# Optimization experiments

Hardware: AMD Instinct MI355X
Metric: run time of the kernel (lower is better)

The kernel has to match this reference:

```python
import jax, jax.numpy as jnp
from jax import lax

D_MODEL = 1024
BATCH = 4
SEQ = 4096
DEPTH = 2

GRID_W = 64
CTX_LEN = 256
EPS = 1e-6
ROPE_BASE = 10000.0

CONV_CH = 256
CONV_K = 31
RET_HEADS = 4
RET_DK = 64
RET_DV = 64
RET_CHUNK = 64
MLA_HEADS = 8
MLA_Q_RANK = 256
MLA_KV_RANK = 128
MLA_NOPE = 64
MLA_ROPE = 32
MLA_V = 64
D_MIX = CONV_CH + RET_HEADS * RET_DV + MLA_HEADS * MLA_V
PROJ_SIZES = (2 * CONV_CH, RET_HEADS * RET_DK, RET_HEADS * RET_DK, RET_HEADS * RET_DV, RET_HEADS * RET_DV,
              MLA_Q_RANK, MLA_KV_RANK, MLA_ROPE)
D_IN = 2 * CONV_CH + 2 * RET_HEADS * RET_DK + 2 * RET_HEADS * RET_DV + MLA_Q_RANK + MLA_KV_RANK + MLA_ROPE
D_FF = ((8 * D_MODEL // 3 + 255) // 256) * 256
ATTN_BLOCK = 128


def rmsnorm(x, g):
    xf = x.astype(jnp.float32)
    y = xf * lax.rsqrt(jnp.mean(xf * xf, axis=-1, keepdims=True) + EPS)
    return (y * g.astype(jnp.float32)).astype(x.dtype)


def layernorm(x, g, b):
    xf = x.astype(jnp.float32)
    mu = jnp.mean(xf, axis=-1, keepdims=True)
    var = jnp.mean(jnp.square(xf - mu), axis=-1, keepdims=True)
    y = (xf - mu) * lax.rsqrt(var + EPS)
    return (y * g.astype(jnp.float32) + b.astype(jnp.float32)).astype(x.dtype)


def modulate(h, shift, scale):
    return h * (1.0 + scale[:, None, :]) + shift[:, None, :]


def _rotate_half_axis(x, pos):
    f = x.shape[-1] // 2
    inv = ROPE_BASE ** (-jnp.arange(f, dtype=jnp.float32) / f)
    ang = pos.astype(jnp.float32)[:, None] * inv[None, :]
    cos = jnp.cos(ang)[None, :, None, :]
    sin = jnp.sin(ang)[None, :, None, :]
    xf = x.astype(jnp.float32)
    x1, x2 = xf[..., :f], xf[..., f:]
    return jnp.concatenate([x1 * cos - x2 * sin, x1 * sin + x2 * cos], axis=-1).astype(x.dtype)


def rope_2d(x, row, col):
    h = x.shape[-1] // 2
    return jnp.concatenate([_rotate_half_axis(x[..., :h], row), _rotate_half_axis(x[..., h:], col)], axis=-1)


def split_proj(p):
    B, T, _ = p.shape
    parts = []
    off = 0
    for s in PROJ_SIZES:
        parts.append(p[..., off:off + s])
        off += s
    a, q, k, v, g, cq, ckv, kr = parts
    q = q.reshape(B, T, RET_HEADS, RET_DK)
    k = k.reshape(B, T, RET_HEADS, RET_DK) * (RET_DK ** -0.5)
    v = v.reshape(B, T, RET_HEADS, RET_DV)
    return a, q, k, v, g, cq, ckv, kr


def conv_module(a, w_dw, b_dw, ln_g, ln_b):
    u, gt = jnp.split(a, 2, axis=-1)
    y = u * jax.nn.sigmoid(gt)
    y = lax.conv_general_dilated(y, w_dw[:, None, :], window_strides=(1,),
                                 padding=[(CONV_K // 2, CONV_K // 2)],
                                 dimension_numbers=('NWC', 'WIO', 'NWC'),
                                 feature_group_count=CONV_CH) + b_dw
    return jax.nn.silu(layernorm(y, ln_g, ln_b))


def retention_dir(q, k, v, log_g, s0, strict):
    B, T, H, DK = q.shape
    DV = v.shape[-1]
    C = RET_CHUNK
    N = T // C

    def chunks(t):
        return t.astype(jnp.float32).reshape(B, N, C, H, t.shape[-1]).transpose(1, 0, 3, 2, 4)

    qc, kc, vc = chunks(q), chunks(k), chunks(v)
    lg = log_g.astype(jnp.float32)[:, None]
    idx = jnp.arange(C, dtype=jnp.float32)
    diff = idx[:, None] - idx[None, :]
    mask = (diff > 0) if strict else (diff >= 0)
    dmat = jnp.where(mask[None], jnp.exp(lg[:, :, None] * jnp.maximum(diff, 0.0)[None]), 0.0)
    xi = jnp.exp(lg * (idx + 1.0))[:, :, None]
    zeta = jnp.exp(lg * (C - 1.0 - idx))[:, :, None]
    g_chunk = jnp.exp(lg * C)[:, :, None]

    def step(s, inp):
        qi, ki, vi = inp
        inner = jnp.einsum('bhcd,bhmd->bhcm', qi, ki) * dmat
        o = jnp.einsum('bhcm,bhmv->bhcv', inner, vi) + jnp.einsum('bhcd,bhdv->bhcv', qi, s) * xi
        s = s * g_chunk + jnp.einsum('bhmd,bhmv->bhdv', ki * zeta, vi)
        return s, o

    s, o = lax.scan(step, s0, (qc, kc, vc))
    o = o.transpose(1, 0, 3, 2, 4).reshape(B, T, H, DV)
    return o, s


def retention_bidir(q, k, v, log_g, s_fwd, s_bwd):
    o_f, sf = retention_dir(q, k, v, log_g[0], s_fwd, False)
    o_b, sb = retention_dir(q[:, ::-1], k[:, ::-1], v[:, ::-1], log_g[1], s_bwd, True)
    return o_f + o_b[:, ::-1], sf, sb


def retention_final_states(k, v, log_g):
    T = k.shape[1]
    pos = jnp.arange(T, dtype=jnp.float32)
    lg = log_g.astype(jnp.float32)
    wf = jnp.exp(lg[0][None, :] * (T - 1.0 - pos)[:, None])
    wb = jnp.exp(lg[1][None, :] * pos[:, None])
    kf = k.astype(jnp.float32)
    vf = v.astype(jnp.float32)
    sf = jnp.einsum('bthd,th,bthv->bhdv', kf, wf, vf)
    sb = jnp.einsum('bthd,th,bthv->bhdv', kf, wb, vf)
    return sf, sb


def head_groupnorm(o, g):
    B, T, H, DV = o.shape
    mu = jnp.mean(o, axis=-1, keepdims=True)
    var = jnp.mean(jnp.square(o - mu), axis=-1, keepdims=True)
    y = ((o - mu) * lax.rsqrt(var + EPS)).reshape(B, T, H * DV)
    return y * g.astype(jnp.float32)


def mla_q(cq, q_norm_g, w_uq, row, col):
    B, T, _ = cq.shape
    q = (rmsnorm(cq, q_norm_g) @ w_uq).reshape(B, T, MLA_HEADS, MLA_NOPE + MLA_ROPE)
    q_nope, q_rope = q[..., :MLA_NOPE], q[..., MLA_NOPE:]
    if row is not None:
        q_rope = rope_2d(q_rope, row, col)
    return jnp.concatenate([q_nope, q_rope], axis=-1)


def mla_kv(ckv, kr, kv_norm_g, w_ukv, row, col):
    B, T, _ = ckv.shape
    kv = (rmsnorm(ckv, kv_norm_g) @ w_ukv).reshape(B, T, MLA_HEADS, MLA_NOPE + MLA_V)
    k_nope, v = kv[..., :MLA_NOPE], kv[..., MLA_NOPE:]
    kr = kr[:, :, None, :]
    if row is not None:
        kr = rope_2d(kr, row, col)
    k = jnp.concatenate([k_nope, jnp.broadcast_to(kr, (B, T, MLA_HEADS, MLA_ROPE))], axis=-1)
    return k, v


def block_attention(q, k, v):
    B, T, H, dq = q.shape
    dv = v.shape[-1]
    nb = T // ATTN_BLOCK
    scale = dq ** -0.5
    qb = q.reshape(B, nb, ATTN_BLOCK, H, dq).transpose(1, 0, 2, 3, 4)

    def one(qi):
        s = jnp.einsum('bqhd,bkhd->bhqk', qi, k).astype(jnp.float32) * scale
        p = jax.nn.softmax(s, axis=-1).astype(v.dtype)
        return jnp.einsum('bhqk,bkhd->bqhd', p, v)

    o = lax.map(one, qb)
    return o.transpose(1, 0, 2, 3, 4).reshape(B, T, H * dv)


def mixer_out(a, o_ret, g, att, conv_w, conv_b, conv_ln_g, conv_ln_b, ret_gn_g, w_out):
    y_conv = conv_module(a, conv_w, conv_b, conv_ln_g, conv_ln_b)
    y_ret = head_groupnorm(o_ret, ret_gn_g).astype(g.dtype) * jax.nn.silu(g)
    return jnp.concatenate([y_conv, y_ret, att], axis=-1) @ w_out


def swiglu(h, w1, w2):
    u, gt = jnp.split(h @ w1, 2, axis=-1)
    return (jax.nn.silu(gt) * u) @ w2


def setup_inputs(seed: int = 0) -> dict:
    key = jax.random.key(seed)
    ks = iter(jax.random.split(key, 32))
    L = DEPTH

    def nrm(shape, scale):
        return jax.random.normal(next(ks), shape, jnp.float32) * scale

    def gain(n):
        return 1.0 + nrm((L, n), 0.02)

    base = jnp.log1p(-jnp.power(2.0, -5.0 - jnp.arange(RET_HEADS, dtype=jnp.float32)))
    return {
        "x": nrm((BATCH, SEQ, D_MODEL), 1.0),
        "c": nrm((BATCH, D_MODEL), 1.0),
        "ctx": nrm((BATCH, CTX_LEN, D_MODEL), 1.0),
        "c_ctx": nrm((D_MODEL,), 1.0),
        "mod_w": nrm((L, D_MODEL, 6 * D_MODEL), 0.5 * D_MODEL ** -0.5),
        "mod_b": nrm((L, 6 * D_MODEL), 0.02),
        "pre1_g": gain(D_MODEL),
        "post1_g": gain(D_MODEL),
        "pre2_g": gain(D_MODEL),
        "post2_g": gain(D_MODEL),
        "w_in": nrm((L, D_MODEL, D_IN), D_MODEL ** -0.5),
        "conv_w": nrm((L, CONV_K, CONV_CH), CONV_K ** -0.5),
        "conv_b": nrm((L, CONV_CH), 0.02),
        "conv_ln_g": gain(CONV_CH),
        "conv_ln_b": nrm((L, CONV_CH), 0.02),
        "ret_log_decay": base[None, None, :] * jnp.exp(nrm((L, 2, RET_HEADS), 0.1)),
        "ret_gn_g": gain(RET_HEADS * RET_DV),
        "mla_q_norm_g": gain(MLA_Q_RANK),
        "mla_w_uq": nrm((L, MLA_Q_RANK, MLA_HEADS * (MLA_NOPE + MLA_ROPE)), MLA_Q_RANK ** -0.5),
        "mla_kv_norm_g": gain(MLA_KV_RANK),
        "mla_w_ukv": nrm((L, MLA_KV_RANK, MLA_HEADS * (MLA_NOPE + MLA_V)), MLA_KV_RANK ** -0.5),
        "w_out": nrm((L, D_MIX, D_MODEL), D_MIX ** -0.5),
        "ffn_w_in": nrm((L, D_MODEL, 2 * D_FF), D_MODEL ** -0.5),
        "ffn_w_out": nrm((L, D_FF, D_MODEL), D_FF ** -0.5),
    }


def reference(x, c, ctx, c_ctx, mod_w, mod_b, pre1_g, post1_g, pre2_g, post2_g, w_in, conv_w, conv_b,
              conv_ln_g, conv_ln_b, ret_log_decay, ret_gn_g, mla_q_norm_g, mla_w_uq, mla_kv_norm_g, mla_w_ukv,
              w_out, ffn_w_in, ffn_w_out):
    B, T, _ = x.shape
    ROWS = T // GRID_W
    row = jnp.repeat(jnp.arange(ROWS, dtype=jnp.int32), GRID_W)
    col = jnp.tile(jnp.arange(GRID_W, dtype=jnp.int32), ROWS)
    xc = ctx
    for l in range(DEPTH):
        last = l == DEPTH - 1
        sh1, sc1, g1, sh2, sc2, g2 = jnp.split(jax.nn.silu(c) @ mod_w[l] + mod_b[l], 6, axis=-1)
        csh1, csc1, cg1, csh2, csc2, cg2 = jnp.split(jax.nn.silu(c_ctx)[None] @ mod_w[l] + mod_b[l], 6, axis=-1)

        pl = modulate(rmsnorm(x, pre1_g[l]), sh1, sc1) @ w_in[l]
        pc = modulate(rmsnorm(xc, pre1_g[l]), csh1, csc1) @ w_in[l]
        aL, qL, kL, vL, gL, cqL, ckvL, krL = split_proj(pl)
        aC, qC, kC, vC, gC, cqC, ckvC, krC = split_proj(pc)

        lgd = ret_log_decay[l]
        if last:
            sf, sb = retention_final_states(kC, vC, lgd)
        else:
            zeros = jnp.zeros((B, RET_HEADS, RET_DK, RET_DV), jnp.float32)
            oC_ret, sf, sb = retention_bidir(qC, kC, vC, lgd, zeros, zeros)
        oL_ret, _, _ = retention_bidir(rope_2d(qL, row, col), rope_2d(kL, row, col), vL, lgd, sf, sb)

        kmC, vmC = mla_kv(ckvC, krC, mla_kv_norm_g[l], mla_w_ukv[l], None, None)
        kmL, vmL = mla_kv(ckvL, krL, mla_kv_norm_g[l], mla_w_ukv[l], row, col)
        qmL = mla_q(cqL, mla_q_norm_g[l], mla_w_uq[l], row, col)
        attL = block_attention(qmL, jnp.concatenate([kmC, kmL], axis=1), jnp.concatenate([vmC, vmL], axis=1))

        yL = mixer_out(aL, oL_ret, gL, attL, conv_w[l], conv_b[l], conv_ln_g[l], conv_ln_b[l], ret_gn_g[l], w_out[l])
        x = x + g1[:, None, :] * rmsnorm(yL, post1_g[l])
        if not last:
            qmC = mla_q(cqC, mla_q_norm_g[l], mla_w_uq[l], None, None)
            attC = block_attention(qmC, kmC, vmC)
            yC = mixer_out(aC, oC_ret, gC, attC, conv_w[l], conv_b[l], conv_ln_g[l], conv_ln_b[l], ret_gn_g[l], w_out[l])
            xc = xc + cg1[:, None, :] * rmsnorm(yC, post1_g[l])

        hL = swiglu(modulate(rmsnorm(x, pre2_g[l]), sh2, sc2), ffn_w_in[l], ffn_w_out[l])
        x = x + g2[:, None, :] * rmsnorm(hL, post2_g[l])
        if not last:
            hC = swiglu(modulate(rmsnorm(xc, pre2_g[l]), csh2, csc2), ffn_w_in[l], ffn_w_out[l])
            xc = xc + cg2[:, None, :] * rmsnorm(hC, post2_g[l])
    return x
```

## Files before the change

### kernel.hip

```cpp
#include <hip/hip_runtime.h>
#include <hip/hip_cooperative_groups.h>
#include <stdint.h>
#include <cstdio>
namespace cg = cooperative_groups;

typedef unsigned short bf16_t;
typedef __attribute__((ext_vector_type(8))) short bf16x8;
typedef __attribute__((ext_vector_type(16))) float f32x16;
typedef __attribute__((ext_vector_type(4))) unsigned u32x4;

#define DEV __device__ __forceinline__
#define MFMA(a, b, c) __builtin_amdgcn_mfma_f32_32x32x16_bf16((a), (b), (c), 0, 0, 0)

constexpr int DM = 1024;
constexpr int NB = 4;
constexpr int SEQ = 4096;
constexpr int CTXL = 256;
constexpr int NL = NB * SEQ;
constexpr int NC = NB * CTXL;
constexpr int MR = NL + NC;
constexpr int DIN = 1952;
constexpr int PST = 2048;
constexpr int DFF = 2816;
constexpr int SKV = CTXL + SEQ;
// ... 154 lines not shown
    COMPUTE(0)
    __builtin_amdgcn_s_setprio(0);
    __builtin_amdgcn_sched_barrier(0);
    LWRITE(x, 1)
    __syncthreads();
    if (kt + 3 < nk) { GLOAD(x, (kt + 3) * 64) }
    __builtin_amdgcn_sched_barrier(0);
    __builtin_amdgcn_s_setprio(1);
    COMPUTE(1)
    __builtin_amdgcn_s_setprio(0);
    __builtin_amdgcn_sched_barrier(0);
    if (kt + 2 < nk) { LWRITE(y, 0) }
    __syncthreads();
  }
#undef GLOAD
#undef LWRITE
#undef COMPUTE
#undef FRAG
#undef MM
}

DEV void store4(bf16_t* dst, float a, float b, float c, float d) {
  uint2 v;
  v.x = cvtpk(a, b);
  v.y = cvtpk(c, d);
  *(uint2*)dst = v;
}

DEV void epi_plain(f32x16 (&acc)[2][2], bf16_t* C, int ldc, int m0, int n0, unsigned char* smem) {
  const int tid = otid(), lane = tid & 63, w = tid >> 6;
  const int wm = w & 1, wn = w >> 1, r = lane & 31, hh = lane >> 5;
#pragma unroll
  for (int ni = 0; ni < 2; ni++)
#pragma unroll
    for (int mi = 0; mi < 2; mi++) {
      unsigned char* dst = smem + (wm * 64 + mi * 32 + r) * 272 + (wn * 64 + ni * 32 + 4 * hh) * 2;
#pragma unroll
      for (int q = 0; q < 4; q++) {
        uint2 v;
        v.x = cvtpk(acc[ni][mi][4 * q], acc[ni][mi][4 * q + 1]);
        v.y = cvtpk(acc[ni][mi][4 * q + 2], acc[ni][mi][4 * q + 3]);
        *(uint2*)(dst + 16 * q) = v;
      }
    }
  __syncthreads();
#pragma unroll
  for (int i = 0; i < 8; i++) {
    const int idx = tid + 256 * i;
    const int row = idx >> 4, ch = idx & 15;
    const uint4 v = *(const uint4*)(smem + row * 272 + ch * 16);
    *(uint4*)(C + (size_t)(m0 + row) * ldc + n0 + ch * 8) = v;
  }
  __syncthreads();
}

DEV void epi_swiglu(f32x16 (&acc)[2][2], bf16_t* Act, int m0, int n0, unsigned char* smem) {
  const int tid = otid(), lane = tid & 63, w = tid >> 6;
  const int wm = w & 1, wn = w >> 1, r = lane & 31, hh = lane >> 5;
#pragma unroll
  for (int mi = 0; mi < 2; mi++) {
    unsigned char* dst = smem + (wm * 64 + mi * 32 + r) * 144 + (wn * 32 + 4 * hh) * 2;
#pragma unroll
    for (int q = 0; q < 4; q++) {
      float o[4];
#pragma unroll
      for (int e = 0; e < 4; e++) o[e] = siluf(acc[1][mi][4 * q + e]) * acc[0][mi][4 * q + e];
      uint2 v;
      v.x = cvtpk(o[0], o[1]);
      v.y = cvtpk(o[2], o[3]);
      *(uint2*)(dst + 16 * q) = v;
    }
  }
  __syncthreads();
#pragma unroll
  for (int i = 0; i < 4; i++) {
    const int idx = tid + 256 * i;
    const int row = idx >> 3, ch = idx & 7;
    const uint4 v = *(const uint4*)(smem + row * 144 + ch * 16);
    *(uint4*)(Act + (size_t)(m0 + row) * DFF + (n0 >> 1) + ch * 8) = v;
  }
  __syncthreads();
}

DEV void epi_win(const Params& p, int l, f32x16 (&acc)[2][2], int m0, int n0) {
  const int lane = otid() & 63, w = otid() >> 6;
  const int wm = w & 1, wn = w >> 1, r = lane & 31, hh = lane >> 5;
  bf16_t* P = (bf16_t*)(p.ws + OFF_P);
  bf16_t* KTF = (bf16_t*)(p.ws + OFF_KTF);
  bf16_t* KTB = (bf16_t*)(p.ws + OFF_KTB);
  bf16_t* VRT = (bf16_t*)(p.ws + OFF_VRT);
  const float2* tab16 = (const float2*)(p.ws + OFF_TAB16);
  const float2* tab8 = (const float2*)(p.ws + OFF_TAB8);
  const float* lgd = p.ret_log_decay + l * 8;
#pragma unroll
  for (int ni = 0; ni < 2; ni++)
#pragma unroll
    for (int mi = 0; mi < 2; mi++) {
      const int nt0 = n0 + wn * 64 + ni * 32;
      if (nt0 >= DIN) continue;
      const int m = m0 + wm * 64 + mi * 32 + r;
      const bool lat = m < NL;
      const int t = m & 4095;
      f32x16 v = acc[ni][mi];
      bool storeP = true;
      if (nt0 >= 512 && nt0 < 1024) {
        if (lat) {
          const int pos = ((nt0 >> 5) & 1) ? (t & 63) : (t >> 6);
#pragma unroll
          for (int rg = 0; rg < 8; rg++) {
            const int i = (rg & 3) + 8 * (rg >> 2) + 4 * hh;
            const float2 cs = tab16[pos * 16 + i];
            const float x1 = v[rg], x2 = v[rg + 8];
            v[rg] = x1 * cs.x - x2 * cs.y;
            v[rg + 8] = x1 * cs.y + x2 * cs.x;
          }
        }
        if (nt0 >= 768) {
#pragma unroll
          for (int i = 0; i < 16; i++) v[i] *= 0.125f;
          const int hk = (nt0 - 768) >> 6;
          const float lf = lgd[hk], lb = lgd[4 + hk];
          const int j = m & 63;
          const float wf = __expf(lf * (float)(63 - j)), wb = __expf(lb * (float)j);
          const int dk0 = nt0 - 768;
#pragma unroll
          for (int rg = 0; rg < 16; rg += 2) {
            const unsigned uf = cvtpk(v[rg] * wf, v[rg + 1] * wf);
            const unsigned ub = cvtpk(v[rg] * wb, v[rg + 1] * wb);
            const size_t o0 = (size_t)(dk0 + nloc(rg, hh)) * MR + m;
            KTF[o0] = (bf16_t)(uf & 0xffff);
            KTF[o0 + MR] = (bf16_t)(uf >> 16);
            KTB[o0] = (bf16_t)(ub & 0xffff);
            KTB[o0 + MR] = (bf16_t)(ub >> 16);
          }
        }
      } else if (nt0 >= 1024 && nt0 < 1280) {
        storeP = false;
        const int dv0 = nt0 - 1024;
#pragma unroll
        for (int rg = 0; rg < 16; rg += 2) {
          const unsigned u = cvtpk(v[rg], v[rg + 1]);
          const size_t o0 = (size_t)(dv0 + nloc(rg, hh)) * MR + m;
          VRT[o0] = (bf16_t)(u & 0xffff);
          VRT[o0 + MR] = (bf16_t)(u >> 16);
        }
      } else if (nt0 == 1920) {
        if (lat) {
#pragma unroll
          for (int g = 0; g < 2; g++) {
            const int pos = g ? (t & 63) : (t >> 6);
#pragma unroll
            for (int e = 0; e < 4; e++) {
              const int rg = 8 * g + e;
              const float2 cs = tab8[pos * 8 + e + 4 * hh];
              const float x1 = v[rg], x2 = v[rg + 4];
              v[rg] = x1 * cs.x - x2 * cs.y;
              v[rg + 4] = x1 * cs.y + x2 * cs.x;
            }
          }
        }
      }
      if (storeP) {
        bf16_t* dst = P + (size_t)m * PST + nt0 + 4 * hh;
#pragma unroll
        for (int q = 0; q < 4; q++) store4(dst + 8 * q, v[4 * q], v[4 * q + 1], v[4 * q + 2], v[4 * q + 3]);
      }
    }
}

DEV void row_scales(const bf16_t* A, int lda, int K, int m0, unsigned char* smem, float& rs0, float& rs1) {
  const int tid = otid(), lane = tid & 63, w = tid >> 6;
  const int wm = w & 1, r = lane & 31;
  const int row = tid >> 1, half = tid & 1;
  const uint4* ptr = (const uint4*)(A + (size_t)(m0 + row) * lda + half * (K / 2));
  float ss = 0.f;
  for (int i = 0; i < K / 16; i++) {
    const uint4 u = ptr[i];
    float a;
    a = bflo(u.x); ss += a * a; a = bfhi(u.x); ss += a * a;
    a = bflo(u.y); ss += a * a; a = bfhi(u.y); ss += a * a;
    a = bflo(u.z); ss += a * a; a = bfhi(u.z); ss += a * a;
    a = bflo(u.w); ss += a * a; a = bfhi(u.w); ss += a * a;
  }
  ss += __shfl_xor(ss, 1);
  float* sf = (float*)smem;
  if (half == 0) sf[row] = rsqrtf(ss / (float)K + EPSF);
  __syncthreads();
  rs0 = sf[wm * 64 + r];
  rs1 = sf[wm * 64 + 32 + r];
  __syncthreads();
}

DEV void mla_q_tile(const Params& p, int mt, int nt, unsigned char* smem) {
  const int lane = otid() & 63, w = otid() >> 6;
  const int wm = w & 1, wn = w >> 1, r = lane & 31, hh = lane >> 5;
  const bf16_t* P = (const bf16_t*)(p.ws + OFF_P);
  const int m0 = mt * 128, n0 = nt * 128;
  float rs[2];
  row_scales(P + 1536, PST, 256, m0, smem, rs[0], rs[1]);
  f32x16 acc[2][2];
  gemm_main(P + 1536, PST, (const bf16_t*)(p.ws + WT_UQ), 256, 4, m0, n0, smem, acc);
  const float2* tab8 = (const float2*)(p.ws + OFF_TAB8);
  bf16_t* QM = (bf16_t*)(p.ws + OFF_QM);
  bf16_t* QC = (bf16_t*)(p.ws + OFF_QC);
  const float qscale = 0.10206207261596575f * 1.4426950408889634f;
#pragma unroll
  for (int ni = 0; ni < 2; ni++)
#pragma unroll
    for (int mi = 0; mi < 2; mi++) {
      const int hq = nt, off = wn * 64 + ni * 32;
      if (off >= 96) continue;
      const int m = m0 + wm * 64 + mi * 32 + r;
      const bool lat = m < NL;
      const int t = m & 4095;
      f32x16 v = acc[ni][mi];
      const float sc = rs[mi] * qscale;
#pragma unroll
      for (int i = 0; i < 16; i++) v[i] *= sc;
      if (off == 64 && lat) {
#pragma unroll
        for (int g = 0; g < 2; g++) {
          const int pos = g ? (t & 63) : (t >> 6);
#pragma unroll
          for (int e = 0; e < 4; e++) {
            const int rg = 8 * g + e;
            const float2 cs = tab8[pos * 8 + e + 4 * hh];
            const float x1 = v[rg], x2 = v[rg + 4];
            v[rg] = x1 * cs.x - x2 * cs.y;
            v[rg + 4] = x1 * cs.y + x2 * cs.x;
          }
        }
      }
      bf16_t* dst;
      if (lat) {
        const int b = m >> 12;
        dst = QM + ((size_t)(b * 8 + hq) * SEQ + t) * 96 + off + 4 * hh;
      } else {
        const int mc = m - NL;
        const int b = mc >> 8, s = mc & 255;
        dst = QC + ((size_t)(b * 8 + hq) * CTXL + s) * 96 + off + 4 * hh;
      }
#pragma unroll
      for (int q = 0; q < 4; q++) store4(dst + 8 * q, v[4 * q], v[4 * q + 1], v[4 * q + 2], v[4 * q + 3]);
    }
}

DEV void mla_kv_tile(const Params& p, int mt, int nt, unsigned char* smem) {
  const int tid = otid(), lane = tid & 63, w = tid >> 6;
  const int wm = w & 1, wn = w >> 1, r = lane & 31, hh = lane >> 5;
  const bf16_t* P = (const bf16_t*)(p.ws + OFF_P);
// ... 169 lines not shown
        u.x = cvtpk(S[mt][qt][o + 0], S[mt][qt][o + 1]);
        u.y = cvtpk(S[mt][qt][o + 2], S[mt][qt][o + 3]);
        u.z = cvtpk(S[mt][qt][o + 4], S[mt][qt][o + 5]);
        u.w = cvtpk(S[mt][qt][o + 6], S[mt][qt][o + 7]);
        pf[qt][ks] = __builtin_bit_cast(bf16x8, u);
      }
    }
#pragma unroll
    for (int ks = 0; ks < 4; ks++) {
      const int ch = ((2 * ks + hh) ^ rsw) << 4;
      const bf16x8 v0 = *(const bf16x8*)(Vl + r * 128 + ch);
      const bf16x8 v1 = *(const bf16x8*)(Vl + (32 + r) * 128 + ch);
#pragma unroll
      for (int qt = 0; qt < QT; qt++) {
        O[0][qt] = MFMA(v0, pf[qt][ks], O[0][qt]);
        O[1][qt] = MFMA(v1, pf[qt][ks], O[1][qt]);
      }
    }
    if (kt + 1 < ntiles) {
      unsigned char* nb = smem + (cur ^ 1) * 21504;
      *(uint4*)(nb + kwo0) = rk0;
      *(uint4*)(nb + kwo1) = rk1;
      *(uint4*)(nb + kwo2) = rk2;
      *(uint4*)(nb + 13312 + vwo) = rv0;
      *(uint4*)(nb + 13312 + vwo + 4096) = rv1;
    }
    __syncthreads();
  }
#pragma unroll
  for (int qt = 0; qt < QT; qt++) {
    const float lt = lrow[qt] + __shfl_xor(lrow[qt], 32);
    const float inv = 1.f / lt;
    const int qi = qw0 + qt * 32 + r;
    const int m = isctx ? (NL + b * CTXL + qi) : (b * SEQ + qi);
#pragma unroll
    for (int dvt = 0; dvt < 2; dvt++) {
      bf16_t* dst = CAT + (size_t)m * DM + 512 + hq * 64 + dvt * 32 + 4 * hh;
#pragma unroll
      for (int q = 0; q < 4; q++)
        store4(dst + 8 * q, O[dvt][qt][4 * q] * inv, O[dvt][qt][4 * q + 1] * inv, O[dvt][qt][4 * q + 2] * inv,
               O[dvt][qt][4 * q + 3] * inv);
    }
  }
}

DEV int chunk_rowbase(int b, int cidx) { return cidx < 4 ? NL + b * CTXL + cidx * 64 : b * SEQ + (cidx - 4) * 64; }

DEV void ret_local_task(const Params& p, int b, int cidx, int h) {
  const int lane = otid() & 63, w = otid() >> 6;
  const int r = lane & 31, hh = lane >> 5;
  const int dvh = w & 1, dkh = w >> 1;
  const int rowbase = chunk_rowbase(b, cidx);
  const bf16_t* VRT = (const bf16_t*)(p.ws + OFF_VRT);
  const bf16_t* KTF = (const bf16_t*)(p.ws + OFF_KTF);
  const bf16_t* KTB = (const bf16_t*)(p.ws + OFF_KTB);
  float* UB = (float*)(p.ws + OFF_UBUF);
  const bf16_t* arow = VRT + (size_t)(h * 64 + dvh * 32 + r) * MR + rowbase + 8 * hh;
  const size_t boff = (size_t)(h * 64 + dkh * 32 + r) * MR + rowbase + 8 * hh;
  bf16x8 va[4], kf[4], kb[4];
#pragma unroll
  for (int s = 0; s < 4; s++) {
    va[s] = *(const bf16x8*)(arow + 16 * s);
    kf[s] = *(const bf16x8*)(KTF + boff + 16 * s);
    kb[s] = *(const bf16x8*)(KTB + boff + 16 * s);
  }
  f32x16 uf, ub;
  zero16(uf);
  zero16(ub);
#pragma unroll
  for (int s = 0; s < 4; s++) {
    uf = MFMA(va[s], kf[s], uf);
    ub = MFMA(va[s], kb[s], ub);
  }
#pragma unroll
  for (int dir = 0; dir < 2; dir++) {
    float* Up = UB + ((((size_t)dir * 4 + b) * 4 + h) * 68 + cidx) * 4096 + (dvh * 32) * 64 + dkh * 32 + r;
#pragma unroll
    for (int rg = 0; rg < 16; rg++) Up[nloc(rg, hh) * 64] = dir == 0 ? uf[rg] : ub[rg];
  }
}

DEV void ret_scan_elem(const Params& p, int l) {
  const int gid = blockIdx.x * 256 + otid();
  const float* UB = (const float*)(p.ws + OFF_UBUF);
  bf16_t* ST = (bf16_t*)(p.ws + OFF_ST);
  for (int idx = gid; idx < 32 * 4096; idx += gridDim.x * 256) {
    const int e = idx & 4095, dbh = idx >> 12;
    const int dir = dbh >> 4, h = dbh & 3;
    const float g64 = __expf(p.ret_log_decay[l * 8 + dir * 4 + h] * 64.f);
    const float* Up = UB + (size_t)dbh * 68 * 4096 + e;
    bf16_t* Sp = ST + (size_t)dbh * 68 * 4096 + e;
    float S = 0.f;
    if (dir == 0) {
#pragma unroll 17
      for (int c = 0; c < 68; c++) {
        Sp[(size_t)c * 4096] = (bf16_t)(cvtpk(S, S) & 0xffff);
        S = S * g64 + Up[(size_t)c * 4096];
      }
    } else {
#pragma unroll
      for (int c = 3; c >= 0; c--) {
        Sp[(size_t)c * 4096] = (bf16_t)(cvtpk(S, S) & 0xffff);
        S = S * g64 + Up[(size_t)c * 4096];
      }
#pragma unroll 16
      for (int c = 67; c >= 4; c--) {
        Sp[(size_t)c * 4096] = (bf16_t)(cvtpk(S, S) & 0xffff);
        S = S * g64 + Up[(size_t)c * 4096];
      }
    }
  }
}

DEV void ret_out_task(const Params& p, int l, int b, int cidx, int hp) {
  const int lane = otid() & 63, w = otid() >> 6;
  const int r = lane & 31, hh = lane >> 5;
  const int h = hp * 2 + (w >> 1), jh = w & 1;
  const int rowbase = chunk_rowbase(b, cidx);
  const bf16_t* P = (const bf16_t*)(p.ws + OFF_P);
  const bf16_t* VRT = (const bf16_t*)(p.ws + OFF_VRT);
  const bf16_t* ST = (const bf16_t*)(p.ws + OFF_ST);
  bf16_t* CAT = (bf16_t*)(p.ws + OFF_CAT);
  const int kap = (r & 0x13) | ((r & 4) << 1) | ((r & 8) >> 1);
  const int j = jh * 32 + r;
  const size_t mrow = (size_t)(rowbase + j);
  bf16x8 qf[4];
#pragma unroll
  for (int s = 0; s < 4; s++) qf[s] = *(const bf16x8*)(P + mrow * PST + 512 + h * 64 + 16 * s + 8 * hh);
  f32x16 X[2];
  zero16(X[0]);
  zero16(X[1]);
#pragma unroll
  for (int mt = 0; mt < 2; mt++)
#pragma unroll
    for (int s = 0; s < 4; s++) {
      const bf16x8 kf = *(const bf16x8*)(P + (size_t)(rowbase + mt * 32 + kap) * PST + 768 + h * 64 + 16 * s + 8 * hh);
      X[mt] = MFMA(kf, qf[s], X[mt]);
    }
  const float lf = p.ret_log_decay[l * 8 + h], lb = p.ret_log_decay[l * 8 + 4 + h];
#pragma unroll
  for (int mt = 0; mt < 2; mt++)
#pragma unroll
    for (int rg = 0; rg < 16; rg++) {
      const int mkey = mt * 32 + (rg & 3) + 4 * ((rg >> 2) & 1) + 8 * hh + 16 * (rg >> 3);
      const int d = j - mkey;
      const float wgt = d >= 0 ? __expf(lf * (float)d) : __expf(lb * (float)(-d));
      X[mt][rg] *= wgt;
    }
  bf16x8 xw[4];
#pragma unroll
  for (int ks = 0; ks < 4; ks++) {
    const int mt = ks >> 1, o = 8 * (ks & 1);
    u32x4 u;
    u.x = cvtpk(X[mt][o + 0], X[mt][o + 1]);
    u.y = cvtpk(X[mt][o + 2], X[mt][o + 3]);
    u.z = cvtpk(X[mt][o + 4], X[mt][o + 5]);
    u.w = cvtpk(X[mt][o + 6], X[mt][o + 7]);
    xw[ks] = __builtin_bit_cast(bf16x8, u);
  }
  f32x16 O[2];
  zero16(O[0]);
  zero16(O[1]);
#pragma unroll
  for (int ks = 0; ks < 4; ks++)
#pragma unroll
    for (int dvt = 0; dvt < 2; dvt++) {
      const bf16x8 vf = *(const bf16x8*)(VRT + (size_t)(h * 64 + dvt * 32 + r) * MR + rowbase + 16 * ks + 8 * hh);
      O[dvt] = MFMA(vf, xw[ks], O[dvt]);
    }
#pragma unroll
  for (int dir = 0; dir < 2; dir++) {
    const bf16_t* Sp = ST + ((((size_t)dir * 4 + b) * 4 + h) * 68 + cidx) * 4096;
    f32x16 T[2];
    zero16(T[0]);
    zero16(T[1]);
#pragma unroll
    for (int s = 0; s < 4; s++)
#pragma unroll
      for (int dvt = 0; dvt < 2; dvt++) {
        const bf16x8 sf = *(const bf16x8*)(Sp + (dvt * 32 + r) * 64 + 16 * s + 8 * hh);
        T[dvt] = MFMA(sf, qf[s], T[dvt]);
      }
    const float xi = dir == 0 ? __expf(lf * (float)(j + 1)) : __expf(lb * (float)(64 - j));
#pragma unroll
    for (int i = 0; i < 16; i++) {
      O[0][i] += xi * T[0][i];
      O[1][i] += xi * T[1][i];
    }
  }
  float s1 = 0.f;
#pragma unroll
  for (int i = 0; i < 16; i++) s1 += O[0][i] + O[1][i];
  s1 += __shfl_xor(s1, 32);
// ... 95 lines not shown
    const float a0 = v.x - mu, a1 = v.y - mu, a2 = v.z - mu, a3 = v.w - mu;
    const float var = wave_sum(a0 * a0 + a1 * a1 + a2 * a2 + a3 * a3) * (1.f / 256.f);
    const float rstd = rsqrtf(var + EPSF);
    store4(CAT + (size_t)(rowbase + t) * DM + lane * 4, siluf(a0 * rstd * lg.x + lb.x), siluf(a1 * rstd * lg.y + lb.y),
           siluf(a2 * rstd * lg.z + lb.z), siluf(a3 * rstd * lg.w + lb.w));
  }
  __syncthreads();
}

DEV void row_phase(const Params& p, int nrows, const float* xs_lat, const float* xs_ctx, const bf16_t* Y,
                   const float* post_g, const float* modL, int gate_chunk, float* xd_lat, float* xd_ctx,
                   const float* pre_g, const float* modN, int sh_chunk, int sc_chunk, bf16_t* Abuf) {
  const int lane = otid() & 63, w = otid() >> 6;
  for (int m = blockIdx.x * 4 + w; m < nrows; m += gridDim.x * 4) {
    const int mb = m < NL ? (m >> 12) : 4;
    const float* xs = m < NL ? xs_lat + (size_t)m * DM : xs_ctx + (size_t)(m - NL) * DM;
    float4 xv[4];
#pragma unroll
    for (int i = 0; i < 4; i++) xv[i] = *(const float4*)(xs + lane * 4 + 256 * i);
    if (Y) {
      float4 yv[4];
      float ss = 0.f;
#pragma unroll
      for (int i = 0; i < 4; i++) {
        const uint2 u = *(const uint2*)(Y + (size_t)m * DM + lane * 4 + 256 * i);
        yv[i] = make_float4(bflo(u.x), bfhi(u.x), bflo(u.y), bfhi(u.y));
        ss += yv[i].x * yv[i].x + yv[i].y * yv[i].y + yv[i].z * yv[i].z + yv[i].w * yv[i].w;
      }
      ss = wave_sum(ss);
      const float rsy = rsqrtf(ss * (1.f / 1024.f) + EPSF);
#pragma unroll
      for (int i = 0; i < 4; i++) {
        const int col = lane * 4 + 256 * i;
        const float4 pg = *(const float4*)(post_g + col);
        const float4 gt = *(const float4*)(modL + (size_t)mb * 6144 + gate_chunk * 1024 + col);
        xv[i].x += gt.x * (yv[i].x * rsy * pg.x);
        xv[i].y += gt.y * (yv[i].y * rsy * pg.y);
        xv[i].z += gt.z * (yv[i].z * rsy * pg.z);
        xv[i].w += gt.w * (yv[i].w * rsy * pg.w);
      }
    }
    if (xd_lat) {
      float* xd = m < NL ? xd_lat + (size_t)m * DM : xd_ctx + (size_t)(m - NL) * DM;
#pragma unroll
      for (int i = 0; i < 4; i++) *(float4*)(xd + lane * 4 + 256 * i) = xv[i];
    }
    if (pre_g) {
      float ss = 0.f;
#pragma unroll
      for (int i = 0; i < 4; i++) ss += xv[i].x * xv[i].x + xv[i].y * xv[i].y + xv[i].z * xv[i].z + xv[i].w * xv[i].w;
      ss = wave_sum(ss);
      const float rs = rsqrtf(ss * (1.f / 1024.f) + EPSF);
#pragma unroll
      for (int i = 0; i < 4; i++) {
        const int col = lane * 4 + 256 * i;
        const float4 g = *(const float4*)(pre_g + col);
        const float4 sh = *(const float4*)(modN + (size_t)mb * 6144 + sh_chunk * 1024 + col);
        const float4 sc = *(const float4*)(modN + (size_t)mb * 6144 + sc_chunk * 1024 + col);
        store4(Abuf + (size_t)m * DM + col, xv[i].x * rs * g.x * (1.f + sc.x) + sh.x, xv[i].y * rs * g.y * (1.f + sc.y) + sh.y,
               xv[i].z * rs * g.z * (1.f + sc.z) + sh.z, xv[i].w * rs * g.w * (1.f + sc.w) + sh.w);
      }
    }
  }
}

DEV void wconv_task(const float* src, int K, int N, bf16_t* dst, int tile, int mode, const float* kscale, unsigned char* smem) {
  const int tid = otid();
  const int nkt = K >> 6;
  const int kt = tile % nkt, ntile = tile / nkt;
  const int k0 = kt * 64, n0 = ntile * 64;
  float* ts = (float*)smem;
  const int nn = tid & 63, kk0 = tid >> 6;
  const int nd = n0 + nn;
  int sc = nd;
  if (mode == 2) {
    const int g = nd >> 6, wi = nd & 63;
    sc = wi < 32 ? g * 32 + wi : DFF + g * 32 + (wi - 32);
  }
  if (mode == 3) {
    const int hq = nd >> 7, wi = nd & 127;
    sc = wi < 96 ? hq * 96 + wi : N;
  }
  const bool valid = sc < N;
#pragma unroll
  for (int i = 0; i < 16; i++) {
    const int kk = kk0 + 4 * i;
    float v = valid ? src[(size_t)(k0 + kk) * N + sc] : 0.f;
    if (kscale) v *= kscale[k0 + kk];
    ts[kk * 65 + nn] = v;
  }
  __syncthreads();
  const int np = tid >> 2, kq = tid & 3;
  float vals[16];
#pragma unroll
  for (int e = 0; e < 16; e++) vals[e] = ts[(kq * 16 + e) * 65 + np];
  uint4 o0, o1;
  o0.x = cvtpk(vals[0], vals[1]); o0.y = cvtpk(vals[2], vals[3]); o0.z = cvtpk(vals[4], vals[5]); o0.w = cvtpk(vals[6], vals[7]);
  o1.x = cvtpk(vals[8], vals[9]); o1.y = cvtpk(vals[10], vals[11]); o1.z = cvtpk(vals[12], vals[13]); o1.w = cvtpk(vals[14], vals[15]);
  uint4* dp = (uint4*)(dst + (size_t)(n0 + np) * K + k0 + kq * 16);
  dp[0] = o0;
  dp[1] = o1;
  __syncthreads();
}

constexpr int WC_WIN = 16 * 32, WC_WOUT = 16 * 16, WC_FIN = 16 * 88, WC_FOUT = 44 * 16, WC_UQ = 4 * 16, WC_UKV = 2 * 16;
constexpr int WC_TOTAL = WC_WIN + WC_WOUT + WC_FIN + WC_FOUT + WC_UQ + WC_UKV;

DEV void wconv_dispatch(const Params& p, int l, int t, unsigned char* smem) {
  if (t < WC_WIN) { wconv_task(p.w_in + (size_t)l * 1024 * DIN, 1024, DIN, (bf16_t*)(p.ws + WT_WIN), t, 0, nullptr, smem); return; }
  t -= WC_WIN;
  if (t < WC_WOUT) { wconv_task(p.w_out + (size_t)l * 1024 * 1024, 1024, 1024, (bf16_t*)(p.ws + WT_WOUT), t, 0, nullptr, smem); return; }
  t -= WC_WOUT;
  if (t < WC_FIN) { wconv_task(p.ffn_w_in + (size_t)l * 1024 * 5632, 1024, 5632, (bf16_t*)(p.ws + WT_FIN), t, 2, nullptr, smem); return; }
  t -= WC_FIN;
  if (t < WC_FOUT) { wconv_task(p.ffn_w_out + (size_t)l * DFF * 1024, DFF, 1024, (bf16_t*)(p.ws + WT_FOUT), t, 0, nullptr, smem); return; }
  t -= WC_FOUT;
  if (t < WC_UQ) { wconv_task(p.mla_w_uq + (size_t)l * 256 * 768, 256, 768, (bf16_t*)(p.ws + WT_UQ), t, 3, p.mla_q_norm_g + l * 256, smem); return; }
  t -= WC_UQ;
  wconv_task(p.mla_w_ukv + (size_t)l * 128 * 1024, 128, 1024, (bf16_t*)(p.ws + WT_UKV), t, 0, p.mla_kv_norm_g + l * 128, smem);
}

DEV void mod_task(const Params& p, int task, unsigned char* smem) {
  const int tid = otid();
  const int l = task / 96, cgp = task % 96, col0 = cgp * 64;
  float* sv = (float*)smem;
  for (int i = tid; i < 5120; i += 256) {
    const int mb = i >> 10, k = i & 1023;
    const float cv = mb < 4 ? p.c[mb * 1024 + k] : p.c_ctx[k];
    sv[i] = siluf(cv);
  }
  __syncthreads();
  const int col = tid & 63, kg = tid >> 6;
  float a0 = 0.f, a1 = 0.f, a2 = 0.f, a3 = 0.f, a4 = 0.f;
  const float* wp = p.mod_w + ((size_t)l * 1024 + kg * 256) * 6144 + col0 + col;
#pragma unroll 8
  for (int k = 0; k < 256; k++) {
    const float wv = wp[(size_t)k * 6144];
    const int kk = kg * 256 + k;
    a0 += sv[kk] * wv;
    a1 += sv[1024 + kk] * wv;
    a2 += sv[2048 + kk] * wv;
    a3 += sv[3072 + kk] * wv;
    a4 += sv[4096 + kk] * wv;
  }
  float* red = sv + 5120;
  red[(kg * 5 + 0) * 64 + col] = a0;
  red[(kg * 5 + 1) * 64 + col] = a1;
  red[(kg * 5 + 2) * 64 + col] = a2;
  red[(kg * 5 + 3) * 64 + col] = a3;
  red[(kg * 5 + 4) * 64 + col] = a4;
  __syncthreads();
  float* modv = (float*)(p.ws + OFF_MODV);
  for (int i = tid; i < 320; i += 256) {
    const int mb = i >> 6, cc = i & 63;
    float s = 0.f;
#pragma unroll
    for (int g = 0; g < 4; g++) s += red[(g * 5 + mb) * 64 + cc];
    modv[(size_t)(l * 5 + mb) * 6144 + col0 + cc] = s + p.mod_b[l * 6144 + col0 + cc];
  }
  __syncthreads();
}

DEV void tab_task(const Params& p) {
  float2* tab16 = (float2*)(p.ws + OFF_TAB16);
  float2* tab8 = (float2*)(p.ws + OFF_TAB8);
  for (int i = otid(); i < 1024 + 512; i += 256) {
    if (i < 1024) {
      const int pos = i >> 4, f = i & 15;
      const float inv = __builtin_amdgcn_exp2f(-(float)f * (13.287712379549449f / 16.f));
      const float ang = (float)pos * inv;
      tab16[i] = make_float2(__cosf(ang), __sinf(ang));
    } else {
      const int ii = i - 1024;
      const int pos = ii >> 3, f = ii & 7;
      const float inv = __builtin_amdgcn_exp2f(-(float)f * (13.287712379549449f / 8.f));
      const float ang = (float)pos * inv;
      tab8[ii] = make_float2(__cosf(ang), __sinf(ang));
    }
  }
}


#define XB_TMO      128
#define XB_XCNT(j)  (256  + 64 * (j))
#define XB_XSUB(j)  (1280 + 64 * (j))
#define XB_XGEN(j)  (2304 + 64 * (j))
#define XB_TOP      3328
#define XB_TOPGEN   3392
#define XCD_BAR_WORDS 3456
#define XB_SPIN_CAP (1u << 20)
DEV unsigned xb_ld(unsigned* p) { return __hip_atomic_load(p, __ATOMIC_RELAXED, __HIP_MEMORY_SCOPE_AGENT); }
DEV unsigned xb_add(unsigned* p, unsigned v) { return __hip_atomic_fetch_add(p, v, __ATOMIC_RELAXED, __HIP_MEMORY_SCOPE_AGENT); }
DEV unsigned xb_xcc_id() { return (unsigned)__builtin_amdgcn_s_getreg((3 << 11) | 20) & 0xFu; }
#define XB_SPIN(cond, bar) do { unsigned _sp = 0; while (cond) { __builtin_amdgcn_s_sleep(1); \
    if ((++_sp & 255u) == 0u) { if (xb_ld(&(bar)[XB_TMO])) break; if (_sp > XB_SPIN_CAP) { atomicAdd(&(bar)[XB_TMO], 1u); break; } } } } while (0)
struct XcdBarrier { unsigned* bar; unsigned x; unsigned nloc, nx; };
DEV void xcd_barrier_complete(unsigned* bar, unsigned x, unsigned& nloc, unsigned& nx) {
  const unsigned G = gridDim.x * gridDim.y * gridDim.z;
  unsigned sum, cnt, mine, sp = 0u;
  for (;;) {
    sum = 0u; cnt = 0u; mine = 0u;
#pragma unroll
    for (unsigned j = 0; j < 16; ++j) { const unsigned c = xb_ld(&bar[XB_XCNT(j)]); sum += c; cnt += (c > 0u) ? 1u : 0u; mine = (j == x) ? c : mine; }
    if (sum == G) break;
    __builtin_amdgcn_s_sleep(1);
    if ((++sp & 255u) == 0u) { if (xb_ld(&bar[XB_TMO])) break; if (sp > XB_SPIN_CAP) { atomicAdd(&bar[XB_TMO], 1u); break; } }
  }
  nloc = mine > 0u ? mine : 1u; nx = cnt > 0u ? cnt : 1u;
}
DEV void xcd_barrier(XcdBarrier& b) {
  asm volatile("s_waitcnt vmcnt(0)" ::: "memory");
  __syncthreads();
  if (otid() == 0) {
    unsigned* bar = b.bar;
    __builtin_amdgcn_s_waitcnt(0);
    if (b.nloc == 0u) xcd_barrier_complete(bar, b.x, b.nloc, b.nx);
    const unsigned nloc = b.nloc, nx = b.nx;
    const unsigned old = xb_add(&bar[XB_XSUB(b.x)], 1u);
    const unsigned gen = old / nloc;
    if (old + 1u == (gen + 1u) * nloc) {
      __builtin_amdgcn_fence(__ATOMIC_RELEASE, "agent");
      asm volatile("s_waitcnt vmcnt(0)" ::: "memory");
      const unsigned og = xb_add(&bar[XB_TOP], 1u);
      const unsigned tg = og / nx;
      if (og + 1u == (tg + 1u) * nx) xb_add(&bar[XB_TOPGEN], 1u);
      else XB_SPIN(xb_ld(&bar[XB_TOPGEN]) == tg, bar);
      __builtin_amdgcn_fence(__ATOMIC_ACQUIRE, "agent");
      xb_add(&bar[XB_XGEN(b.x)], 1u);
      asm volatile("s_waitcnt vmcnt(0)" ::: "memory");
    } else {
      XB_SPIN(xb_ld(&bar[XB_XGEN(b.x)]) == gen, bar);
      __builtin_amdgcn_fence(__ATOMIC_ACQUIRE, "agent");
      asm volatile("s_waitcnt vmcnt(0)" ::: "memory");
    }
  }
  b.nloc = __builtin_amdgcn_readfirstlane(b.nloc);
  b.nx = __builtin_amdgcn_readfirstlane(b.nx);
  __syncthreads();
}

constexpr int ATT_QT = 1;
constexpr int ATT_QB = 128 * ATT_QT;

DEV void run_phase(const Params& pin, int ph, unsigned char* smem) {
  Params p = pin;
  {
    size_t zoff;
    asm volatile("s_mov_b64 %0, 0" : "=s"(zoff));
    p.ws = pin.ws + zoff;
  }
  const int bid = blockIdx.x, nb = gridDim.x;
  float* modv = (float*)(p.ws + OFF_MODV);
  float* XC = (float*)(p.ws + OFF_XC);
  bf16_t* ABUF = (bf16_t*)(p.ws + OFF_ABUF);
  bf16_t* YB = (bf16_t*)(p.ws + OFF_Y);
  if (ph == 0) {
    const int total = WC_TOTAL + 192 + 1;
    for (int t = bid; t < total; t += nb) {
      if (t < 192) mod_task(p, t, smem);
      else if (t == 192) tab_task(p);
      else wconv_dispatch(p, 0, t - 193, smem);
    }
    return;
  }
  if (ph == 1) {
    row_phase(p, MR, p.x, p.ctx, nullptr, nullptr, nullptr, 0, nullptr, nullptr, p.pre1_g, modv, 0, 1, ABUF);
    return;
  }
  const int l = (ph - 2) / 10;
  int k = (ph - 2) % 10;
  if (k == 2) { ret_scan_elem(p, l); return; }
  if (k > 2) k -= 1;
  const bool last = (l == 1);
  const int MT_ALL = MR / 128, MT_ACT = last ? NL / 128 : MR / 128;
  switch (k) {
    case 0: {
      const int total = MT_ALL * 16;
      for (int t = bid; t < total; t += nb) {
        const int mt = t % MT_ALL, nt = t / MT_ALL;
        f32x16 acc[2][2];
        gemm_main(ABUF, DM, (const bf16_t*)(p.ws + WT_WIN), DM, 16, mt * 128, nt * 128, smem, acc);
        epi_win(p, l, acc, mt * 128, nt * 128);
      }
    } break;
    case 1: {
      const int nconv = (last ? NL : MR) / 32;
      const int nloc_t = 4 * 68 * 4;
      const int total = nloc_t + nconv;
      for (int t = bid; t < total; t += nb) {
        if (t < nloc_t) ret_local_task(p, (t >> 2) & 3, t >> 4, t & 3);
        else conv_task(p, l, t - nloc_t, smem);
      }
    } break;
    case 2: {
      const int nq = MT_ACT * 8, nkv = MT_ALL * 8;
      const int nret = (last ? 64 : 68) * 4 * 2;
      const int total = nq + nkv + nret;
      for (int t = bid; t < total; t += nb) {
        if (t < nq) mla_q_tile(p, t % MT_ACT, t / MT_ACT, smem);
        else if (t < nq + nkv) { const int u = t - nq; mla_kv_tile(p, u % MT_ALL, u / MT_ALL, smem); }
        else {
          const int u = t - nq - nkv;
          const int hp = u & 1, bb = (u >> 1) & 3, cc = u >> 3;
          ret_out_task(p, l, bb, last ? cc + 4 : cc, hp);
        }
      }
    } break;
    case 3: {
      const int nlat = 32 * (SEQ / ATT_QB);
      const int nctx = last ? 0 : 32 * (CTXL / ATT_QB);
      const int total = nlat + nctx;
      for (int t = bid; t < total; t += nb) {
        if (t < nlat) {
          const int bh = t % 32, qb = t / 32;
          attn_task<ATT_QT>(p, bh >> 3, bh & 7, qb * ATT_QB, false, SKV, smem);
        } else {
          const int u = t - nlat;
          const int bh = u % 32, qb = u / 32;
          attn_task<ATT_QT>(p, bh >> 3, bh & 7, qb * ATT_QB, true, CTXL, smem);
        }
      }
    } break;
    case 4: {
      const int total = MT_ACT * 8;
      for (int t = bid; t < total; t += nb) {
        const int mt = t % MT_ACT, nt = t / MT_ACT;
        f32x16 acc[2][2];
        gemm_main((const bf16_t*)(p.ws + OFF_CAT), DM, (const bf16_t*)(p.ws + WT_WOUT), DM, 16, mt * 128, nt * 128, smem, acc);
        epi_plain(acc, YB, DM, mt * 128, nt * 128, smem);
      }
    } break;
    case 5: {
      const float* ml = modv + (size_t)l * 5 * 6144;
      row_phase(p, last ? NL : MR, l == 0 ? p.x : p.out, l == 0 ? p.ctx : XC, YB, p.post1_g + l * DM, ml, 2, p.out, XC,
                p.pre2_g + l * DM, ml, 3, 4, ABUF);
    } break;
    case 6: {
      const int total = MT_ACT * 44;
      for (int t = bid; t < total; t += nb) {
        const int mt = t % MT_ACT, nt = t / MT_ACT;
        f32x16 acc[2][2];
        gemm_main(ABUF, DM, (const bf16_t*)(p.ws + WT_FIN), DM, 16, mt * 128, nt * 128, smem, acc);
        epi_swiglu(acc, (bf16_t*)(p.ws + OFF_ACT), mt * 128, nt * 128, smem);
      }
    } break;
    case 7: {
      const int total = MT_ACT * 8;
      for (int t = bid; t < total; t += nb) {
        const int mt = t % MT_ACT, nt = t / MT_ACT;
        f32x16 acc[2][2];
        gemm_main((const bf16_t*)(p.ws + OFF_ACT), DFF, (const bf16_t*)(p.ws + WT_FOUT), DFF, 44, mt * 128, nt * 128, smem, acc);
        epi_plain(acc, YB, DM, mt * 128, nt * 128, smem);
      }
    } break;
    case 8: {
      const float* ml = modv + (size_t)l * 5 * 6144;
      if (!last) {
        for (int t = bid; t < WC_TOTAL; t += nb) wconv_dispatch(p, 1, t, smem);
        const float* mn = modv + (size_t)(l + 1) * 5 * 6144;
        row_phase(p, MR, p.out, XC, YB, p.post2_g + l * DM, ml, 5, p.out, XC, p.pre1_g + (l + 1) * DM, mn, 0, 1, ABUF);
      } else {
        row_phase(p, NL, p.out, XC, YB, p.post2_g + l * DM, ml, 5, p.out, XC, nullptr, nullptr, 0, 0, nullptr);
      }
    } break;
  }
// ... 59 lines not shown
```

Measured before the change: 2.334 ms.

## Stage input-projection epilogue through LDS for coalesced stores and batch scan loads

The input-projection GEMM epilogue now stages tiles in shared memory and writes them out as coalesced 16-byte rows. The transposed K (forward and backward decay-weighted) and V outputs are also staged transposed in LDS, replacing scattered 2-byte global stores. The retention scan preloads all 68 chunk values into registers before running the recurrence and then writes the states in a batch. Weight conversion hoists its global loads, and the modulation prologue uses unrolled loads. The cost is extra LDS round trips with block barriers and higher register pressure in the scan.

```diff
diff --git a/kernel.hip b/kernel.hip
--- a/kernel.hip
+++ b/kernel.hip
@@ -260,90 +260,128 @@
   __syncthreads();
 }
 
-DEV void epi_win(const Params& p, int l, f32x16 (&acc)[2][2], int m0, int n0) {
+DEV void stage_rowmajor(f32x16 (&acc)[2][2], unsigned char* smem) {
+  const int lane = otid() & 63, w = otid() >> 6;
+  const int wm = w & 1, wn = w >> 1, r = lane & 31, hh = lane >> 5;
+#pragma unroll
+  for (int ni = 0; ni < 2; ni++)
+#pragma unroll
+    for (int mi = 0; mi < 2; mi++) {
+      unsigned char* dst = smem + (wm * 64 + mi * 32 + r) * 272 + (wn * 64 + ni * 32 + 4 * hh) * 2;
+#pragma unroll
+      for (int q = 0; q < 4; q++) {
+        uint2 v;
+        v.x = cvtpk(acc[ni][mi][4 * q], acc[ni][mi][4 * q + 1]);
+        v.y = cvtpk(acc[ni][mi][4 * q + 2], acc[ni][mi][4 * q + 3]);
+        *(uint2*)(dst + 16 * q) = v;
+      }
+    }
+}
+DEV void stage_transposed(f32x16 (&acc)[2][2], float sc0, float sc1, unsigned char* smem) {
+  const int lane = otid() & 63, w = otid() >> 6;
+  const int wm = w & 1, wn = w >> 1, r = lane & 31, hh = lane >> 5;
+#pragma unroll
+  for (int ni = 0; ni < 2; ni++)
+#pragma unroll
+    for (int mi = 0; mi < 2; mi++) {
+      const float sc = mi ? sc1 : sc0;
+      unsigned char* dst = smem + (wn * 64 + ni * 32 + 4 * hh) * 272 + (wm * 64 + mi * 32 + r) * 2;
+#pragma unroll
+      for (int rg = 0; rg < 16; rg += 2) {
+        const unsigned u = cvtpk(acc[ni][mi][rg] * sc, acc[ni][mi][rg + 1] * sc);
+        const int o0 = ((rg & 3) + 8 * (rg >> 2)) * 272;
+        *(bf16_t*)(dst + o0) = (bf16_t)(u & 0xffff);
+        *(bf16_t*)(dst + o0 + 272) = (bf16_t)(u >> 16);
+      }
+    }
+}
+DEV void flush_tile(bf16_t* dst, size_t ld, unsigned char* smem) {
+  const int tid = otid();
+#pragma unroll
+  for (int i = 0; i < 8; i++) {
+    const int idx = tid + 256 * i;
+    const int row = idx >> 4, ch = idx & 15;
+    const uint4 v = *(const uint4*)(smem + row * 272 + ch * 16);
+    *(uint4*)(dst + (size_t)row * ld + ch * 8) = v;
+  }
+}
+
+DEV void epi_win(const Params& p, int l, f32x16 (&acc)[2][2], int m0, int n0, unsigned char* smem) {
   const int lane = otid() & 63, w = otid() >> 6;
   const int wm = w & 1, wn = w >> 1, r = lane & 31, hh = lane >> 5;
   bf16_t* P = (bf16_t*)(p.ws + OFF_P);
-  bf16_t* KTF = (bf16_t*)(p.ws + OFF_KTF);
-  bf16_t* KTB = (bf16_t*)(p.ws + OFF_KTB);
-  bf16_t* VRT = (bf16_t*)(p.ws + OFF_VRT);
   const float2* tab16 = (const float2*)(p.ws + OFF_TAB16);
   const float2* tab8 = (const float2*)(p.ws + OFF_TAB8);
-  const float* lgd = p.ret_log_decay + l * 8;
-#pragma unroll
-  for (int ni = 0; ni < 2; ni++)
-#pragma unroll
-    for (int mi = 0; mi < 2; mi++) {
-      const int nt0 = n0 + wn * 64 + ni * 32;
-      if (nt0 >= DIN) continue;
-      const int m = m0 + wm * 64 + mi * 32 + r;
-      const bool lat = m < NL;
-      const int t = m & 4095;
-      f32x16 v = acc[ni][mi];
-      bool storeP = true;
-      if (nt0 >= 512 && nt0 < 1024) {
-        if (lat) {
-          const int pos = ((nt0 >> 5) & 1) ? (t & 63) : (t >> 6);
-#pragma unroll
-          for (int rg = 0; rg < 8; rg++) {
-            const int i = (rg & 3) + 8 * (rg >> 2) + 4 * hh;
-            const float2 cs = tab16[pos * 16 + i];
-            const float x1 = v[rg], x2 = v[rg + 8];
-            v[rg] = x1 * cs.x - x2 * cs.y;
-            v[rg + 8] = x1 * cs.y + x2 * cs.x;
+  const bool isq = n0 >= 512 && n0 < 768, isk = n0 >= 768 && n0 < 1024, isv = n0 >= 1024 && n0 < 1280;
+  if (isq || isk || n0 == 1920) {
+#pragma unroll
+    for (int ni = 0; ni < 2; ni++)
+#pragma unroll
+      for (int mi = 0; mi < 2; mi++) {
+        const int nt0 = n0 + wn * 64 + ni * 32;
+        const int m = m0 + wm * 64 + mi * 32 + r;
+        const bool lat = m < NL;
+        const int t = m & 4095;
+        if (n0 == 1920) {
+          if (nt0 == 1920 && lat) {
+#pragma unroll
+            for (int g = 0; g < 2; g++) {
+              const int pos = g ? (t & 63) : (t >> 6);
+#pragma unroll
+              for (int e = 0; e < 4; e++) {
+                const int rg = 8 * g + e;
+                const float2 cs = tab8[pos * 8 + e + 4 * hh];
+                const float x1 = acc[ni][mi][rg], x2 = acc[ni][mi][rg + 4];
+                acc[ni][mi][rg] = x1 * cs.x - x2 * cs.y;
+                acc[ni][mi][rg + 4] = x1 * cs.y + x2 * cs.x;
+              }
+            }
+          }
+        } else {
+          if (lat) {
+            const int pos = ((nt0 >> 5) & 1) ? (t & 63) : (t >> 6);
+#pragma unroll
+            for (int rg = 0; rg < 8; rg++) {
+              const int i = (rg & 3) + 8 * (rg >> 2) + 4 * hh;
+              const float2 cs = tab16[pos * 16 + i];
+              const float x1 = acc[ni][mi][rg], x2 = acc[ni][mi][rg + 8];
+              acc[ni][mi][rg] = x1 * cs.x - x2 * cs.y;
+              acc[ni][mi][rg + 8] = x1 * cs.y + x2 * cs.x;
+            }
+          }
+          if (isk) {
+#pragma unroll
+            for (int i = 0; i < 16; i++) acc[ni][mi][i] *= 0.125f;
           }
         }
-        if (nt0 >= 768) {
-#pragma unroll
-          for (int i = 0; i < 16; i++) v[i] *= 0.125f;
-          const int hk = (nt0 - 768) >> 6;
-          const float lf = lgd[hk], lb = lgd[4 + hk];
-          const int j = m & 63;
-          const float wf = __expf(lf * (float)(63 - j)), wb = __expf(lb * (float)j);
-          const int dk0 = nt0 - 768;
-#pragma unroll
-          for (int rg = 0; rg < 16; rg += 2) {
-            const unsigned uf = cvtpk(v[rg] * wf, v[rg + 1] * wf);
-            const unsigned ub = cvtpk(v[rg] * wb, v[rg + 1] * wb);
-            const size_t o0 = (size_t)(dk0 + nloc(rg, hh)) * MR + m;
-            KTF[o0] = (bf16_t)(uf & 0xffff);
-            KTF[o0 + MR] = (bf16_t)(uf >> 16);
-            KTB[o0] = (bf16_t)(ub & 0xffff);
-            KTB[o0 + MR] = (bf16_t)(ub >> 16);
-          }
-        }
-      } else if (nt0 >= 1024 && nt0 < 1280) {
-        storeP = false;
-        const int dv0 = nt0 - 1024;
-#pragma unroll
-        for (int rg = 0; rg < 16; rg += 2) {
-          const unsigned u = cvtpk(v[rg], v[rg + 1]);
-          const size_t o0 = (size_t)(dv0 + nloc(rg, hh)) * MR + m;
-          VRT[o0] = (bf16_t)(u & 0xffff);
-          VRT[o0 + MR] = (bf16_t)(u >> 16);
-        }
-      } else if (nt0 == 1920) {
-        if (lat) {
-#pragma unroll
-          for (int g = 0; g < 2; g++) {
-            const int pos = g ? (t & 63) : (t >> 6);
-#pragma unroll
-            for (int e = 0; e < 4; e++) {
-              const int rg = 8 * g + e;
-              const float2 cs = tab8[pos * 8 + e + 4 * hh];
-              const float x1 = v[rg], x2 = v[rg + 4];
-              v[rg] = x1 * cs.x - x2 * cs.y;
-              v[rg + 4] = x1 * cs.y + x2 * cs.x;
-            }
-          }
-        }
-      }
-      if (storeP) {
-        bf16_t* dst = P + (size_t)m * PST + nt0 + 4 * hh;
-#pragma unroll
-        for (int q = 0; q < 4; q++) store4(dst + 8 * q, v[4 * q], v[4 * q + 1], v[4 * q + 2], v[4 * q + 3]);
-      }
-    }
+      }
+  }
+  if (!isv) {
+    stage_rowmajor(acc, smem);
+    __syncthreads();
+    flush_tile(P + (size_t)m0 * PST + n0, PST, smem);
+    __syncthreads();
+  }
+  if (isk) {
+    const float* lgd = p.ret_log_decay + l * 8;
+    const int hk = ((n0 - 768) >> 6) + wn;
+    const float lf = lgd[hk], lb = lgd[4 + hk];
+    const int j0 = (m0 + wm * 64 + r) & 63;
+    stage_transposed(acc, __expf(lf * (float)(63 - j0)), __expf(lf * (float)(63 - ((j0 + 32) & 63))), smem);
+    __syncthreads();
+    flush_tile((bf16_t*)(p.ws + OFF_KTF) + (size_t)(n0 - 768) * MR + m0, MR, smem);
+    __syncthreads();
+    stage_transposed(acc, __expf(lb * (float)j0), __expf(lb * (float)((j0 + 32) & 63)), smem);
+    __syncthreads();
+    flush_tile((bf16_t*)(p.ws + OFF_KTB) + (size_t)(n0 - 768) * MR + m0, MR, smem);
+    __syncthreads();
+  }
+  if (isv) {
+    stage_transposed(acc, 1.f, 1.f, smem);
+    __syncthreads();
+    flush_tile((bf16_t*)(p.ws + OFF_VRT) + (size_t)(n0 - 1024) * MR + m0, MR, smem);
+    __syncthreads();
+  }
 }
 
 DEV void row_scales(const bf16_t* A, int lda, int K, int m0, unsigned char* smem, float& rs0, float& rs1) {
@@ -679,33 +717,39 @@
 
 DEV void ret_scan_elem(const Params& p, int l) {
   const int gid = blockIdx.x * 256 + otid();
-  const float* UB = (const float*)(p.ws + OFF_UBUF);
-  bf16_t* ST = (bf16_t*)(p.ws + OFF_ST);
+  const float* __restrict__ UB = (const float*)(p.ws + OFF_UBUF);
+  bf16_t* __restrict__ ST = (bf16_t*)(p.ws + OFF_ST);
   for (int idx = gid; idx < 32 * 4096; idx += gridDim.x * 256) {
     const int e = idx & 4095, dbh = idx >> 12;
     const int dir = dbh >> 4, h = dbh & 3;
     const float g64 = __expf(p.ret_log_decay[l * 8 + dir * 4 + h] * 64.f);
     const float* Up = UB + (size_t)dbh * 68 * 4096 + e;
     bf16_t* Sp = ST + (size_t)dbh * 68 * 4096 + e;
+    float u[68];
+#pragma unroll
+    for (int c = 0; c < 68; c++) u[c] = Up[(size_t)c * 4096];
+    float sv[68];
     float S = 0.f;
     if (dir == 0) {
-#pragma unroll 17
+#pragma unroll
       for (int c = 0; c < 68; c++) {
-        Sp[(size_t)c * 4096] = (bf16_t)(cvtpk(S, S) & 0xffff);
-        S = S * g64 + Up[(size_t)c * 4096];
+        sv[c] = S;
+        S = S * g64 + u[c];
       }
     } else {
 #pragma unroll
       for (int c = 3; c >= 0; c--) {
-        Sp[(size_t)c * 4096] = (bf16_t)(cvtpk(S, S) & 0xffff);
-        S = S * g64 + Up[(size_t)c * 4096];
-      }
-#pragma unroll 16
+        sv[c] = S;
+        S = S * g64 + u[c];
+      }
+#pragma unroll
       for (int c = 67; c >= 4; c--) {
-        Sp[(size_t)c * 4096] = (bf16_t)(cvtpk(S, S) & 0xffff);
-        S = S * g64 + Up[(size_t)c * 4096];
-      }
-    }
+        sv[c] = S;
+        S = S * g64 + u[c];
+      }
+    }
+#pragma unroll
+    for (int c = 0; c < 68; c++) Sp[(size_t)c * 4096] = (bf16_t)(cvtpk(sv[c], sv[c]) & 0xffff);
   }
 }
 
@@ -967,10 +1011,14 @@
     sc = wi < 96 ? hq * 96 + wi : N;
   }
   const bool valid = sc < N;
+  const int scc = valid ? sc : 0;
+  float lv[16];
+#pragma unroll
+  for (int i = 0; i < 16; i++) lv[i] = src[(size_t)(k0 + kk0 + 4 * i) * N + scc];
 #pragma unroll
   for (int i = 0; i < 16; i++) {
     const int kk = kk0 + 4 * i;
-    float v = valid ? src[(size_t)(k0 + kk) * N + sc] : 0.f;
+    float v = valid ? lv[i] : 0.f;
     if (kscale) v *= kscale[k0 + kk];
     ts[kk * 65 + nn] = v;
   }
@@ -1009,10 +1057,15 @@
   const int tid = otid();
   const int l = task / 96, cgp = task % 96, col0 = cgp * 64;
   float* sv = (float*)smem;
-  for (int i = tid; i < 5120; i += 256) {
-    const int mb = i >> 10, k = i & 1023;
-    const float cv = mb < 4 ? p.c[mb * 1024 + k] : p.c_ctx[k];
-    sv[i] = siluf(cv);
+#pragma unroll
+  for (int j = 0; j < 16; j++) {
+    const int i = tid + 256 * j;
+    sv[i] = siluf(p.c[i]);
+  }
+#pragma unroll
+  for (int j = 0; j < 4; j++) {
+    const int i = tid + 256 * j;
+    sv[4096 + i] = siluf(p.c_ctx[i]);
   }
   __syncthreads();
   const int col = tid & 63, kg = tid >> 6;
@@ -1165,7 +1218,7 @@
         const int mt = t % MT_ALL, nt = t / MT_ALL;
         f32x16 acc[2][2];
         gemm_main(ABUF, DM, (const bf16_t*)(p.ws + WT_WIN), DM, 16, mt * 128, nt * 128, smem, acc);
-        epi_win(p, l, acc, mt * 128, nt * 128);
+        epi_win(p, l, acc, mt * 128, nt * 128, smem);
       }
     } break;
     case 1: {
```

Measured after the change: 2.219 ms. 4.9% less time.
